# Optimization experiments

Measured on AMD Instinct MI355X. Metric: run time of the kernel, lower is better.

## Reference

```python
import jax, jax.numpy as jnp
from jax import lax

D_MODEL = 1024
BATCH = 4
SEQ = 8192
DEPTH = 1
DEC_BATCH = 16
DEC_SEQ = 32
PAST_LEN = 2048

CHUNK = 64
EPS = 1e-6
ROPE_BASE = 10000.0
H_RET = 4
W_RET = D_MODEL // 2
DH_RET = W_RET // H_RET
H_ML = 4
W_ML = D_MODEL // 2
DH_ML = W_ML // H_ML
CONV_W = 4
PEER_HEADS = 8
N_KEYS = 128
N_EXPERTS = N_KEYS * N_KEYS
PEER_TOPK = 16
PEER_DQ = 256
PEER_DQ_HALF = PEER_DQ // 2
PEER_BLOCK = 256
D_PLE = 256
N_IN = 4 * W_RET + 3 * W_ML + 2 * H_ML + 2 * D_MODEL


def rmsnorm(x, g):
    xf = x.astype(jnp.float32)
    y = xf * lax.rsqrt(jnp.mean(xf * xf, axis=-1, keepdims=True) + EPS)
    return (y * g.astype(jnp.float32)).astype(x.dtype)


def head_rmsnorm(y, g):
    B, T, H, d = y.shape
    y = y * lax.rsqrt(jnp.mean(y * y, axis=-1, keepdims=True) + EPS)
    return y.reshape(B, T, H * d) * g.astype(jnp.float32)


def rope(x, pos):
    half = x.shape[-1] // 2
    inv = ROPE_BASE ** (-jnp.arange(half, dtype=jnp.float32) / half)
    ang = pos.astype(jnp.float32)[:, None] * inv[None, :]
    cos = jnp.cos(ang)[None, :, None, :]
    sin = jnp.sin(ang)[None, :, None, :]
    x1, x2 = x[..., :half], x[..., half:]
    return jnp.concatenate([x1 * cos - x2 * sin, x1 * sin + x2 * cos], axis=-1)


def split_cols(z):
    sizes = (W_RET, W_RET, W_RET, W_RET, W_ML, W_ML, W_ML, H_ML, H_ML, D_MODEL, D_MODEL)
    out = []
    off = 0
    for s in sizes:
        out.append(z[..., off:off + s])
        off += s
    return out


def causal_conv(x, buf, w, b):
    T = x.shape[1]
    xp = jnp.concatenate([buf, x], axis=1)
    y = b + xp[:, 0:T] * w[0]
    for j in range(1, CONV_W):
        y = y + xp[:, j:j + T] * w[j]
    return y, xp[:, T:]


def retention_chunkwise(q, k, v, s0):
    B, T, H, dk = q.shape
    dv = v.shape[-1]
    L = min(CHUNK, T)
    nc = T // L
    to_c = lambda t: t.reshape(B, nc, L, H, t.shape[-1]).transpose(0, 3, 1, 2, 4)
    q, k, v = to_c(q), to_c(k), to_c(v)
    lg = jnp.log1p(-jnp.exp2(-5.0 - jnp.arange(H, dtype=jnp.float32)))
    idx = jnp.arange(L, dtype=jnp.float32)
    diff = idx[:, None] - idx[None, :]
    dmask = jnp.where(diff >= 0, jnp.exp(lg[:, None, None] * jnp.maximum(diff, 0.0)), 0.0)
    scores = jnp.einsum('bhcid,bhcsd->bhcis', q, k) * dmask[None, :, None]
    o = jnp.einsum('bhcis,bhcse->bhcie', scores, v)
    w_end = jnp.exp(lg[:, None] * (L - 1 - idx)[None, :])
    ds = jnp.einsum('bhcsd,bhcse->bhcde', k * w_end[None, :, None, :, None], v)
    g_chunk = jnp.exp(lg * L)[None, :, None, None]

    def step(s, ds_c):
        return g_chunk * s + ds_c, s

    s_fin, s_prev = lax.scan(step, s0, jnp.moveaxis(ds, 2, 0))
    s_prev = jnp.moveaxis(s_prev, 0, 2)
    w_read = jnp.exp(lg[:, None] * (idx + 1.0)[None, :])
    o = o + jnp.einsum('bhcid,bhcde->bhcie', q * w_read[None, :, None, :, None], s_prev)
    return o.transpose(0, 2, 3, 1, 4).reshape(B, T, H, dv), s_fin


def mlstm_chunkwise(q, k, v, ig, fg, c0, n0, m0):
    B, T, H, dk = q.shape
    L = min(CHUNK, T)
    nc = T // L
    to_c = lambda t: t.reshape(B, nc, L, H, t.shape[-1]).transpose(1, 0, 3, 2, 4)
    to_cg = lambda t: t.reshape(B, nc, L, H).transpose(1, 0, 3, 2)
    causal = jnp.tril(jnp.ones((L, L), dtype=bool))

    def step(carry, xs):
        c, n, m = carry
        qc, kc, vc, ic, lfc = xs
        F = jnp.cumsum(lfc, axis=-1)
        log_d = jnp.where(causal, ic[..., None, :] + F[..., :, None] - F[..., None, :], -jnp.inf)
        inter = m[..., None] + F
        m_t = jnp.maximum(inter, jnp.max(log_d, axis=-1))
        dw = jnp.exp(log_d - m_t[..., None])
        a = jnp.exp(inter - m_t)
        s = jnp.einsum('bhid,bhsd->bhis', qc, kc) * dw
        num = jnp.einsum('bhis,bhse->bhie', s, vc) + a[..., None] * jnp.einsum('bhid,bhde->bhie', qc, c)
        den = jnp.sum(s, axis=-1) + a * jnp.einsum('bhid,bhd->bhi', qc, n)
        hc = num / jnp.maximum(jnp.abs(den), jnp.exp(-m_t))[..., None]
        m_new = m_t[..., -1]
        w_end = jnp.exp(ic + F[..., -1:] - F - m_new[..., None])
        a_end = jnp.exp(m + F[..., -1] - m_new)
        kw = kc * w_end[..., None]
        c_new = a_end[..., None, None] * c + jnp.einsum('bhsd,bhse->bhde', kw, vc)
        n_new = a_end[..., None] * n + jnp.sum(kw, axis=-2)
        return (c_new, n_new, m_new), hc

    logf = jax.nn.log_sigmoid(fg)
    (c, n, m), h = lax.scan(step, (c0, n0, m0), (to_c(q), to_c(k), to_c(v), to_cg(ig), to_cg(logf)))
    h = h.transpose(1, 0, 3, 2, 4).reshape(B, T, H, -1)
    return h, c, n, m


def peer_ffn(h, w_pq, peer_keys, peer_u, peer_v):
    B, T, D = h.shape
    n = B * T
    nb = -(-n // PEER_BLOCK)
    flat = jnp.pad(h.reshape(n, D), ((0, nb * PEER_BLOCK - n), (0, 0)))

    def one_block(xb):
        q = (xb @ w_pq).reshape(PEER_BLOCK, PEER_HEADS, 2, PEER_DQ_HALF)
        s = jnp.einsum('tnhd,nhkd->tnhk', q, peer_keys).astype(jnp.float32)
        s1, i1 = lax.top_k(s[:, :, 0], PEER_TOPK)
        s2, i2 = lax.top_k(s[:, :, 1], PEER_TOPK)
        cand = (s1[..., :, None] + s2[..., None, :]).reshape(PEER_BLOCK, PEER_HEADS, PEER_TOPK * PEER_TOPK)
        sc, ci = lax.top_k(cand, PEER_TOPK)
        e = (jnp.take_along_axis(i1, ci // PEER_TOPK, axis=-1) * N_KEYS
             + jnp.take_along_axis(i2, ci % PEER_TOPK, axis=-1))
        g = jax.nn.softmax(sc, axis=-1)
        act = jax.nn.gelu(jnp.einsum('td,tnkd->tnk', xb, peer_u[e]).astype(jnp.float32), approximate=False)
        return jnp.einsum('tnk,tnkd->td', (g * act).astype(xb.dtype), peer_v[e])

    out = lax.map(one_block, flat.reshape(nb, PEER_BLOCK, D))
    return out.reshape(nb * PEER_BLOCK, D)[:n].reshape(B, T, D)


def hybrid_layer(x, p, pos, s_ret, c_ml, n_ml, m_ml, conv_buf,
                 g_mix, w_in, g_ret_gn, w_mq, w_mk, conv_w, conv_b, b_i, b_f, g_ml_gn, w_skip,
                 w_up_r, w_up_m, w_out, g_ffn, w_pq, peer_keys, peer_u, peer_v, g_ple, w_pg, w_ple):
    B, T, _ = x.shape
    f32 = jnp.float32
    dt = x.dtype
    h = rmsnorm(x, g_mix)
    z = h @ w_in
    q_r, k_r, v_r, gt_r, xm, v_m, o_m, i_m, f_m, gate_r, gate_m = split_cols(z)
    heads = lambda t, H: t.astype(f32).reshape(B, T, H, -1)
    q_r = rope(heads(q_r, H_RET), pos)
    k_r = rope(heads(k_r, H_RET), pos) * (DH_RET ** -0.5)
    o_ret, s_ret_new = retention_chunkwise(q_r, k_r, heads(v_r, H_RET), s_ret.astype(f32))
    y_r = jax.nn.silu(gt_r.astype(f32)) * head_rmsnorm(o_ret, g_ret_gn)
    xc, conv_new = causal_conv(xm, conv_buf.astype(dt), conv_w, conv_b)
    c = jax.nn.silu(xc.astype(f32))
    ch = c.reshape(B, T, H_ML, DH_ML)
    q_m = jnp.einsum('bthd,hde->bthe', ch, w_mq.astype(f32))
    k_m = jnp.einsum('bthd,hde->bthe', ch, w_mk.astype(f32)) * (DH_ML ** -0.5)
    ig = i_m.astype(f32) + b_i.astype(f32)
    fg = f_m.astype(f32) + b_f.astype(f32)
    h_m, c_new, n_new, m_new = mlstm_chunkwise(q_m, k_m, heads(v_m, H_ML), ig, fg,
                                               c_ml.astype(f32), n_ml.astype(f32), m_ml.astype(f32))
    y_m = jax.nn.sigmoid(o_m.astype(f32)) * (head_rmsnorm(h_m, g_ml_gn) + w_skip.astype(f32) * c)
    merged = (jax.nn.sigmoid(gate_r) * (y_r.astype(dt) @ w_up_r)
              + jax.nn.sigmoid(gate_m) * (y_m.astype(dt) @ w_up_m))
    x = x + merged @ w_out
    x = x + peer_ffn(rmsnorm(x, g_ffn), w_pq, peer_keys, peer_u, peer_v)
    x = x + (p @ w_ple) * jax.nn.sigmoid(rmsnorm(x, g_ple) @ w_pg)
    return x, s_ret_new, c_new, n_new, m_new, conv_new


def setup_inputs(seed: int = 0) -> dict:
    key = jax.random.key(seed)
    ks = jax.random.split(key, 32)
    f32 = jnp.float32
    nrm = lambda k, shape, scale: scale * jax.random.normal(k, shape, f32)
    gain = lambda k, shape: 1.0 + 0.05 * jax.random.normal(k, shape, f32)
    return {
        "x_prompt": nrm(ks[0], (BATCH, SEQ, D_MODEL), 1.0),
        "x_sample": nrm(ks[1], (DEC_BATCH, DEC_SEQ, D_MODEL), 1.0),
        "p_prompt": nrm(ks[2], (DEPTH, BATCH, SEQ, D_PLE), 1.0),
        "p_sample": nrm(ks[3], (DEPTH, DEC_BATCH, DEC_SEQ, D_PLE), 1.0),
        "state_ret": nrm(ks[4], (DEPTH, DEC_BATCH, H_RET, DH_RET, DH_RET), 0.5),
        "state_mlstm_C": nrm(ks[5], (DEPTH, DEC_BATCH, H_ML, DH_ML, DH_ML), 0.3),
        "state_mlstm_n": nrm(ks[6], (DEPTH, DEC_BATCH, H_ML, DH_ML), 0.3),
        "state_mlstm_m": nrm(ks[7], (DEPTH, DEC_BATCH, H_ML), 1.0),
        "state_conv": nrm(ks[8], (DEPTH, DEC_BATCH, CONV_W - 1, W_ML), 1.0),
        "g_mix": gain(ks[9], (DEPTH, D_MODEL)),
        "w_in": nrm(ks[10], (DEPTH, D_MODEL, N_IN), D_MODEL ** -0.5),
        "g_ret_gn": gain(ks[11], (DEPTH, W_RET)),
        "w_mq": nrm(ks[12], (DEPTH, H_ML, DH_ML, DH_ML), DH_ML ** -0.5),
        "w_mk": nrm(ks[13], (DEPTH, H_ML, DH_ML, DH_ML), DH_ML ** -0.5),
        "conv_w": nrm(ks[14], (DEPTH, CONV_W, W_ML), CONV_W ** -0.5),
        "conv_b": nrm(ks[15], (DEPTH, W_ML), 0.02),
        "b_i": nrm(ks[16], (DEPTH, H_ML), 0.1),
        "b_f": jnp.linspace(3.0, 6.0, H_ML, dtype=f32)[None, :] + nrm(ks[17], (DEPTH, H_ML), 0.1),
        "g_ml_gn": gain(ks[18], (DEPTH, W_ML)),
        "w_skip": gain(ks[19], (DEPTH, W_ML)),
        "w_up_r": nrm(ks[20], (DEPTH, W_RET, D_MODEL), W_RET ** -0.5),
        "w_up_m": nrm(ks[21], (DEPTH, W_ML, D_MODEL), W_ML ** -0.5),
        "w_out": nrm(ks[22], (DEPTH, D_MODEL, D_MODEL), D_MODEL ** -0.5),
        "g_ffn": gain(ks[23], (DEPTH, D_MODEL)),
        "w_pq": nrm(ks[24], (DEPTH, D_MODEL, PEER_HEADS * PEER_DQ), D_MODEL ** -0.5),
        "peer_keys": nrm(ks[25], (DEPTH, PEER_HEADS, 2, N_KEYS, PEER_DQ_HALF), PEER_DQ_HALF ** -0.5),
        "peer_u": nrm(ks[26], (DEPTH, N_EXPERTS, D_MODEL), D_MODEL ** -0.5),
        "peer_v": nrm(ks[27], (DEPTH, N_EXPERTS, D_MODEL), 0.1),
        "g_ple": gain(ks[28], (DEPTH, D_MODEL)),
        "w_pg": nrm(ks[29], (DEPTH, D_MODEL, D_MODEL), D_MODEL ** -0.5),
        "w_ple": nrm(ks[30], (DEPTH, D_PLE, D_MODEL), D_PLE ** -0.5),
        "g_final": gain(ks[31], (D_MODEL,)),
    }


def reference(x_prompt, x_sample, p_prompt, p_sample, state_ret, state_mlstm_C, state_mlstm_n,
# ... rest of the reference not shown
```

## Files before the change

### kernel.hip

```cpp
#include <hip/hip_runtime.h>
#include <hip/hip_cooperative_groups.h>
#include <cstdio>
namespace cg = cooperative_groups;

typedef unsigned short bfu;
typedef __attribute__((ext_vector_type(8))) short bf16x8;
typedef __attribute__((ext_vector_type(16))) float f32x16;

#define MT 33280
#define MP 32768
#define NTHREADS 256
#define EPS 1e-6f

struct Params {
  const float *xp, *xs, *pp, *ps, *st_ret, *st_C, *st_n, *st_m, *st_conv, *g_mix, *w_in, *g_ret_gn, *w_mq,
      *w_mk, *conv_w, *conv_b, *b_i, *b_f, *g_ml_gn, *w_skip, *w_up_r, *w_up_m, *w_out, *g_ffn, *w_pq,
      *peer_keys, *peer_u, *peer_v, *g_ple, *w_pg, *w_ple, *g_final;
  float* out;
  char* ws;
};

constexpr size_t O_WT_IN = 0;
constexpr size_t O_WT_UPR = O_WT_IN + 5632ull * 1024 * 2;
constexpr size_t O_WT_UPM = O_WT_UPR + 1024ull * 512 * 2;
constexpr size_t O_WT_OUT = O_WT_UPM + 1024ull * 512 * 2;
constexpr size_t O_WT_PQ = O_WT_OUT + 1024ull * 1024 * 2;
constexpr size_t O_WT_PG = O_WT_PQ + 2048ull * 1024 * 2;
constexpr size_t O_WT_PLE = O_WT_PG + 1024ull * 1024 * 2;
constexpr size_t O_KEYS = O_WT_PLE + 1024ull * 256 * 2;
constexpr size_t O_WT_MQ = O_KEYS + 16ull * 128 * 128 * 2;
constexpr size_t O_WT_MK = O_WT_MQ + 4ull * 128 * 128 * 2;
constexpr size_t O_COS = O_WT_MK + 4ull * 128 * 128 * 2;
constexpr size_t O_SIN = O_COS + 8192ull * 64 * 4;
constexpr size_t O_FQ = O_SIN + 8192ull * 64 * 4;
constexpr size_t O_UQ = O_FQ + (size_t)MT * 16;
constexpr size_t O_CMQ = O_UQ + (size_t)MT * 16;
constexpr size_t O_FL = O_CMQ + (size_t)MT * 16;
constexpr size_t O_UC = O_FL + 16384;
constexpr size_t O_AEND = O_UC + 16384;
constexpr size_t O_MCS = O_AEND + 16384;
constexpr size_t O_DN = O_MCS + 16384;
constexpr size_t O_DSS = O_DN + 2112ull * 128 * 4;
constexpr size_t O_GPRE = O_DSS + 2ull * 64 * 16384 * 2;
constexpr size_t O_BAR = O_GPRE + (size_t)MT * 32;
constexpr size_t O_SMALL_END = O_BAR + 16384;
constexpr size_t SLOT0 = 40ull << 20;
constexpr size_t USZ = (size_t)MT * 512 * 2;
static_assert(O_SMALL_END <= SLOT0, "small region overflow");
#define SLOT(i) (SLOT0 + (size_t)(i) * USZ)
constexpr size_t SB_T = 16ull * 128 * 8192;

constexpr size_t OO_Y = 0;
constexpr size_t OO_RETP = (size_t)MT * 1024;
constexpr size_t OO_CP = OO_RETP + 262144;
constexpr size_t OO_NP = OO_CP + 262144;
constexpr size_t OO_MP = OO_NP + 2048;
constexpr size_t OO_CONVP = OO_MP + 16;
constexpr size_t OO_RETS = OO_CONVP + 6144;
constexpr size_t OO_CS = OO_RETS + 1048576;
constexpr size_t OO_NS = OO_CS + 1048576;
constexpr size_t OO_MS = OO_NS + 8192;
constexpr size_t OO_CONVS = OO_MS + 64;

constexpr int SMEM_BYTES = 81152;

__device__ __forceinline__ bfu f2bf(float f) {
  unsigned u = __float_as_uint(f);
  u += 0x7fffu + ((u >> 16) & 1u);
  return (bfu)(u >> 16);
}
__device__ __forceinline__ float bf2f(bfu b) { return __uint_as_float(((unsigned)b) << 16); }
__device__ __forceinline__ unsigned pack2(float a, float b) { return (unsigned)f2bf(a) | ((unsigned)f2bf(b) << 16); }
__device__ __forceinline__ void unpack8(uint4 v, float* f) {
  f[0] = bf2f(v.x & 0xffff); f[1] = bf2f(v.x >> 16); f[2] = bf2f(v.y & 0xffff); f[3] = bf2f(v.y >> 16);
  f[4] = bf2f(v.z & 0xffff); f[5] = bf2f(v.z >> 16); f[6] = bf2f(v.w & 0xffff); f[7] = bf2f(v.w >> 16);
}
__device__ __forceinline__ uint4 pack8(const float* f) {
  uint4 o; o.x = pack2(f[0], f[1]); o.y = pack2(f[2], f[3]); o.z = pack2(f[4], f[5]); o.w = pack2(f[6], f[7]);
  return o;
}
__device__ __forceinline__ float wave_sum(float v) {
#pragma unroll
  for (int o = 32; o > 0; o >>= 1) v += __shfl_xor(v, o);
  return v;
}
__device__ __forceinline__ float wave_max(float v) {
#pragma unroll
  for (int o = 32; o > 0; o >>= 1) v = fmaxf(v, __shfl_xor(v, o));
  return v;
}
__device__ __forceinline__ float dpp_ror_add(float s, const int ctrl_sel) {
  int v = __float_as_int(s);
  int t;
  if (ctrl_sel == 8) t = __builtin_amdgcn_update_dpp(0, v, 0x128, 0xf, 0xf, false);
  else if (ctrl_sel == 4) t = __builtin_amdgcn_update_dpp(0, v, 0x124, 0xf, 0xf, false);
  else if (ctrl_sel == 2) t = __builtin_amdgcn_update_dpp(0, v, 0x122, 0xf, 0xf, false);
  else t = __builtin_amdgcn_update_dpp(0, v, 0x121, 0xf, 0xf, false);
  return s + __int_as_float(t);
}
__device__ __forceinline__ float reduce4(float p0, float p1, float p2, float p3) {
  auto r = __builtin_amdgcn_permlane32_swap(__float_as_int(p0), __float_as_int(p2), false, false);
  float sA = __int_as_float(r[0]) + __int_as_float(r[1]);
  r = __builtin_amdgcn_permlane32_swap(__float_as_int(p1), __float_as_int(p3), false, false);
  float sB = __int_as_float(r[0]) + __int_as_float(r[1]);
  r = __builtin_amdgcn_permlane16_swap(__float_as_int(sA), __float_as_int(sB), false, false);
  float s = __int_as_float(r[0]) + __int_as_float(r[1]);
  s = dpp_ror_add(s, 8); s = dpp_ror_add(s, 4); s = dpp_ror_add(s, 2); s = dpp_ror_add(s, 1);
  return s;
}
__device__ __forceinline__ float sigmoidf_(float x) { return 1.f / (1.f + __expf(-x)); }
__device__ __forceinline__ const float* xrow(const Params& P, int r) {
  return r < MP ? P.xp + (size_t)r * 1024 : P.xs + (size_t)(r - MP) * 1024;
}


#define XB_TMO      128
#define XB_XCNT(j)  (256  + 64 * (j))
#define XB_XSUB(j)  (1280 + 64 * (j))
#define XB_XGEN(j)  (2304 + 64 * (j))
#define XB_TOP      3328
#define XB_TOPGEN   3392
#define XCD_BAR_WORDS 3456
#define XB_SPIN_CAP (1u << 22)
#define LAS __attribute__((address_space(3)))
__device__ __forceinline__ unsigned xb_ld(unsigned* p) { return __hip_atomic_load(p, __ATOMIC_RELAXED, __HIP_MEMORY_SCOPE_AGENT); }
__device__ __forceinline__ unsigned xb_add(unsigned* p, unsigned v) { return __hip_atomic_fetch_add(p, v, __ATOMIC_RELAXED, __HIP_MEMORY_SCOPE_AGENT); }
__device__ __forceinline__ unsigned xb_xcc_id() { return (unsigned)__builtin_amdgcn_s_getreg((3 << 11) | 20) & 0xFu; }
#define XB_SPIN(cond, bar) do { unsigned _sp = 0; while (cond) { __builtin_amdgcn_s_sleep(1); \
    if ((++_sp & 255u) == 0u) { if (xb_ld(&(bar)[XB_TMO])) break; if (_sp > XB_SPIN_CAP) { atomicAdd(&(bar)[XB_TMO], 1u); break; } } } } while (0)
struct XcdBarrier { unsigned* bar; unsigned x; volatile LAS unsigned* st; };
__device__ __forceinline__ XcdBarrier xcd_barrier_post(unsigned* bar, volatile LAS unsigned* st) {
  XcdBarrier b; b.bar = bar; b.x = xb_xcc_id(); b.st = st;
  if (threadIdx.x == 0) (void)xb_add(&bar[XB_XCNT(b.x)], 1u);
  return b;
}
__device__ __forceinline__ void xcd_barrier_complete(unsigned* bar, unsigned x, unsigned& nloc, unsigned& nx) {
  const unsigned G = gridDim.x * gridDim.y * gridDim.z;
  unsigned sum, cnt, mine, sp = 0u;
  for (;;) {
    sum = 0u; cnt = 0u; mine = 0u;
#pragma unroll
    for (unsigned j = 0; j < 16; ++j) { const unsigned c = xb_ld(&bar[XB_XCNT(j)]); sum += c; cnt += (c > 0u) ? 1u : 0u; mine = (j == x) ? c : mine; }
    if (sum == G) break;
    __builtin_amdgcn_s_sleep(1);
    if ((++sp & 255u) == 0u) { if (xb_ld(&bar[XB_TMO])) break; if (sp > XB_SPIN_CAP) { atomicAdd(&bar[XB_TMO], 1u); break; } }
  }
  nloc = mine > 0u ? mine : 1u; nx = cnt > 0u ? cnt : 1u;
}
__device__ __forceinline__ void xcd_barrier(const XcdBarrier& b) {
  asm volatile("s_waitcnt vmcnt(0)" ::: "memory");
  __syncthreads();
  if (threadIdx.x == 0) {
    unsigned* bar = b.bar;
    __builtin_amdgcn_s_waitcnt(0);
    unsigned nloc = b.st[0], nx = b.st[1];
    if (nloc == 0u) { xcd_barrier_complete(bar, b.x, nloc, nx); b.st[0] = nloc; b.st[1] = nx; }
    const unsigned old = xb_add(&bar[XB_XSUB(b.x)], 1u);
    const unsigned gen = old / nloc;
    if (old + 1u == (gen + 1u) * nloc) {
      __builtin_amdgcn_fence(__ATOMIC_RELEASE, "agent");
      asm volatile("s_waitcnt vmcnt(0)" ::: "memory");
      const unsigned og = xb_add(&bar[XB_TOP], 1u);
      const unsigned tg = og / nx;
      if (og + 1u == (tg + 1u) * nx) xb_add(&bar[XB_TOPGEN], 1u);
      else XB_SPIN(xb_ld(&bar[XB_TOPGEN]) == tg, bar);
      __builtin_amdgcn_fence(__ATOMIC_ACQUIRE, "agent");
      xb_add(&bar[XB_XGEN(b.x)], 1u);
      asm volatile("s_waitcnt vmcnt(0)" ::: "memory");
    } else {
      XB_SPIN(xb_ld(&bar[XB_XGEN(b.x)]) == gen, bar);
      __builtin_amdgcn_fence(__ATOMIC_ACQUIRE, "agent");
      asm volatile("s_waitcnt vmcnt(0)" ::: "memory");
    }
  }
  __syncthreads();
}

__device__ __forceinline__ void gemm_acc(f32x16 (&acc)[2][2], const bfu* __restrict__ A, int lda,
                                         const bfu* __restrict__ Bt, int ldb, int K, bfu* sA, bfu* sB) {
  const int tid = threadIdx.x, lane = tid & 63, w = tid >> 6, wm = w & 1, wn = w >> 1;
  const int lr = tid >> 3, lkc = (tid & 7) * 8;
  const bfu* Ap = A + (size_t)lr * lda + lkc;
  const bfu* Bp = Bt + (size_t)lr * ldb + lkc;
  const size_t a32 = (size_t)32 * lda, b32 = (size_t)32 * ldb;
  uint4 ra0, ra1, ra2, ra3, rb0, rb1, rb2, rb3;
#define GLOAD(k)                                                                  \
  ra0 = *(const uint4*)(Ap + (k)); ra1 = *(const uint4*)(Ap + a32 + (k));         \
  ra2 = *(const uint4*)(Ap + 2 * a32 + (k)); ra3 = *(const uint4*)(Ap + 3 * a32 + (k)); \
  rb0 = *(const uint4*)(Bp + (k)); rb1 = *(const uint4*)(Bp + b32 + (k));         \
  rb2 = *(const uint4*)(Bp + 2 * b32 + (k)); rb3 = *(const uint4*)(Bp + 3 * b32 + (k));
  GLOAD(0)
  bfu* sAp = sA + lr * 72 + lkc;
  bfu* sBp = sB + lr * 72 + lkc;
  constexpr int BUF = 2 * 128 * 72;
  __syncthreads();
  *(uint4*)(sAp) = ra0; *(uint4*)(sAp + 32 * 72) = ra1; *(uint4*)(sAp + 64 * 72) = ra2; *(uint4*)(sAp + 96 * 72) = ra3;
  *(uint4*)(sBp) = rb0; *(uint4*)(sBp + 32 * 72) = rb1; *(uint4*)(sBp + 64 * 72) = rb2; *(uint4*)(sBp + 96 * 72) = rb3;
  __syncthreads();
  if (64 < K) { GLOAD(64) }
  int cur = 0;
  for (int k0 = 0; k0 < K; k0 += 64) {
    const bfu* cA = sA + cur * BUF;
    const bfu* cB = sB + cur * BUF;
#pragma unroll
    for (int ks = 0; ks < 4; ++ks) {
      bf16x8 af[2], bfr[2];
#pragma unroll
      for (int mi = 0; mi < 2; ++mi)
        af[mi] = *(const bf16x8*)(cA + (wm * 64 + mi * 32 + (lane & 31)) * 72 + ks * 16 + (lane >> 5) * 8);
#pragma unroll
      for (int ni = 0; ni < 2; ++ni)
        bfr[ni] = *(const bf16x8*)(cB + (wn * 32 + ni * 64 + (lane & 31)) * 72 + ks * 16 + (lane >> 5) * 8);
#pragma unroll
      for (int mi = 0; mi < 2; ++mi)
#pragma unroll
        for (int ni = 0; ni < 2; ++ni)
          acc[mi][ni] = __builtin_amdgcn_mfma_f32_32x32x16_bf16(af[mi], bfr[ni], acc[mi][ni], 0, 0, 0);
    }
    if (k0 + 64 < K) {
      bfu* nA = sAp + (cur ^ 1) * BUF;
      bfu* nB = sBp + (cur ^ 1) * BUF;
      *(uint4*)(nA) = ra0; *(uint4*)(nA + 32 * 72) = ra1; *(uint4*)(nA + 64 * 72) = ra2; *(uint4*)(nA + 96 * 72) = ra3;
      *(uint4*)(nB) = rb0; *(uint4*)(nB + 32 * 72) = rb1; *(uint4*)(nB + 64 * 72) = rb2; *(uint4*)(nB + 96 * 72) = rb3;
      __syncthreads();
      if (k0 + 128 < K) { GLOAD(k0 + 128) }
      cur ^= 1;
    }
  }
}
__device__ __forceinline__ void zero_acc(f32x16 (&acc)[2][2]) {
#pragma unroll
  for (int a = 0; a < 2; ++a)
#pragma unroll
    for (int b = 0; b < 2; ++b)
#pragma unroll
      for (int i = 0; i < 16; ++i) acc[a][b][i] = 0.f;
}
#define EPI_BEGIN                                                      \
  const int e_lane = threadIdx.x & 63, e_w = threadIdx.x >> 6;         \
  const int e_wm = e_w & 1, e_wn = e_w >> 1;                            \
  const int cl = e_wn * 32 + (e_lane & 31);                             \
  _Pragma("unroll") for (int mi = 0; mi < 2; ++mi)                      \
  _Pragma("unroll") for (int q = 0; q < 4; ++q) {                       \
    const int r0 = e_wm * 64 + mi * 32 + q * 8 + 4 * (e_lane >> 5);
#define EPI_END }

#define ST_LD 136
#define ST32_LD 132
__device__ __forceinline__ void copyout_bf16(const bfu* sT, bfu* dst, int ld) {
  const int tid = threadIdx.x;
#pragma unroll
  for (int i = 0; i < 8; ++i) {
    int id = tid + i * 256, row = id >> 4, c8 = (id & 15) * 8;
    *(uint4*)(dst + (size_t)row * ld + c8) = *(const uint4*)(sT + row * ST_LD + c8);
  }
}
__device__ __forceinline__ void stage_rm(bfu* sT, const f32x16 (&acc)[2][2], float sc) {
  EPI_BEGIN
#pragma unroll
    for (int j = 0; j < 4; ++j) {
      sT[(r0 + j) * ST_LD + cl] = f2bf(acc[mi][0][q * 4 + j] * sc);
      sT[(r0 + j) * ST_LD + cl + 64] = f2bf(acc[mi][1][q * 4 + j] * sc);
    }
  EPI_END
}

__device__ __forceinline__ void tile_map(int L, int nM, int nN, int& pm, int& pn) {
  const int nwg = nM * nN;
  const int q = nwg >> 3, r = nwg & 7, xcd = L & 7, off = L >> 3;
  int wgid = (xcd < r ? xcd * (q + 1) : r * (q + 1) + (xcd - r) * q) + off;
  const int nig = 8 * nN, gid = wgid / nig, fm = gid * 8;
  const int gsz = (nM - fm) < 8 ? (nM - fm) : 8;
  pm = fm + (wgid % nig) % gsz;
  pn = (wgid % nig) / gsz;
}
__device__ void transpose_w(const float* __restrict__ src, int K, int N, int src_ld, bfu* __restrict__ dst,
                            int remap, int gtid, int gstride) {
  int total = N * (K / 8);
  for (int i = gtid; i < total; i += gstride) {
    int n = i % N, kg = i / N;
    int col = (remap && n >= 3584) ? n + 8 : n;
    float v[8];
#pragma unroll
    for (int j = 0; j < 8; ++j) v[j] = src[(size_t)(kg * 8 + j) * src_ld + col];
    uint4 o;
    o.x = pack2(v[0], v[1]); o.y = pack2(v[2], v[3]); o.z = pack2(v[4], v[5]); o.w = pack2(v[6], v[7]);
    *(uint4*)(dst + (size_t)n * K + kg * 8) = o;
  }
}
__device__ void transpose_w_lds(const float* __restrict__ src, int K, int N, int src_ld, bfu* __restrict__ dst,
                                int remap, float* st, int boff) {
  const int tid = threadIdx.x;
  const int tilesN = N >> 6, ntile = (K >> 6) * tilesN;
  for (int t = (int)((blockIdx.x + gridDim.x - (boff % gridDim.x)) % gridDim.x); t < ntile; t += gridDim.x) {
    const int kt = t / tilesN, nt = t - kt * tilesN;
    {
      const int row = tid >> 2, c16 = (tid & 3) * 16;
      const int n0 = nt * 64 + c16;
      const int col = (remap && n0 >= 3584) ? n0 + 8 : n0;
      const float* sp = src + (size_t)(kt * 64 + row) * src_ld + col;
#pragma unroll
      for (int j = 0; j < 4; ++j) {
        float4 v = *(const float4*)(sp + j * 4);
        float* d = st + row * 65 + c16 + j * 4;
        d[0] = v.x; d[1] = v.y; d[2] = v.z; d[3] = v.w;
      }
    }
    __syncthreads();
    {
      const int n = tid >> 2, kc = (tid & 3) * 16;
#pragma unroll
      for (int hf = 0; hf < 2; ++hf) {
        float f[8];
#pragma unroll
        for (int j = 0; j < 8; ++j) f[j] = st[(kc + hf * 8 + j) * 65 + n];
        uint4 o;
        o.x = pack2(f[0], f[1]); o.y = pack2(f[2], f[3]); o.z = pack2(f[4], f[5]); o.w = pack2(f[6], f[7]);
        *(uint4*)(dst + (size_t)(nt * 64 + n) * K + kt * 64 + kc + hf * 8) = o;
      }
    }
    __syncthreads();
  }
}
__device__ void convert_bf(const float* __restrict__ src, bfu* __restrict__ dst, size_t n8, int gtid, int gstride) {
  for (size_t i = gtid; i < n8; i += gstride) {
    float4 a = *(const float4*)(src + i * 8), b = *(const float4*)(src + i * 8 + 4);
    uint4 o;
    o.x = pack2(a.x, a.y); o.y = pack2(a.z, a.w); o.z = pack2(b.x, b.y); o.w = pack2(b.z, b.w);
    *(uint4*)(dst + i * 8) = o;
  }
}

__device__ void prep_rows(const Params& P) {
  const int lane = threadIdx.x & 63, w = threadIdx.x >> 6;
  bfu* hbuf = (bfu*)(P.ws + SLOT(0));
  float* gpre = (float*)(P.ws + O_GPRE);
  for (int r = blockIdx.x * 4 + w; r < MT; r += gridDim.x * 4) {
    const float* xr = xrow(P, r);
    float4 v[4];
    float ss = 0.f;
#pragma unroll
    for (int i = 0; i < 4; ++i) {
      v[i] = *(const float4*)(xr + i * 256 + lane * 4);
      ss += v[i].x * v[i].x + v[i].y * v[i].y + v[i].z * v[i].z + v[i].w * v[i].w;
    }
    ss = wave_sum(ss);
    float rstd = rsqrtf(ss * (1.f / 1024.f) + EPS);
    float ga[8];
#pragma unroll
    for (int j = 0; j < 8; ++j) ga[j] = 0.f;
#pragma unroll
    for (int i = 0; i < 4; ++i) {
      float4 g = *(const float4*)(P.g_mix + i * 256 + lane * 4);
      float hv[4] = {v[i].x * rstd * g.x, v[i].y * rstd * g.y, v[i].z * rstd * g.z, v[i].w * rstd * g.w};
      uint2 o; o.x = pack2(hv[0], hv[1]); o.y = pack2(hv[2], hv[3]);
      *(uint2*)(hbuf + (size_t)r * 1024 + i * 256 + lane * 4) = o;
#pragma unroll
      for (int j = 0; j < 4; ++j) {
        const float* wr = P.w_in + (size_t)(i * 256 + lane * 4 + j) * 5640 + 3584;
        float4 w0 = *(const float4*)wr, w1 = *(const float4*)(wr + 4);
        ga[0] += hv[j] * w0.x; ga[1] += hv[j] * w0.y; ga[2] += hv[j] * w0.z; ga[3] += hv[j] * w0.w;
        ga[4] += hv[j] * w1.x; ga[5] += hv[j] * w1.y; ga[6] += hv[j] * w1.z; ga[7] += hv[j] * w1.w;
      }
    }
    float si = reduce4(ga[0], ga[1], ga[2], ga[3]);
    float sf = reduce4(ga[4], ga[5], ga[6], ga[7]);
    if ((lane & 15) == 0) {
      int k = lane >> 4;
      gpre[(size_t)r * 8 + k] = si + P.b_i[k];
      gpre[(size_t)r * 8 + 4 + k] = sf + P.b_f[k];
    }
  }
}
__device__ void gate_scan(const Params& P) {
  const int lane = threadIdx.x & 63, w = threadIdx.x >> 6;
  const float* gpre = (const float*)(P.ws + O_GPRE);
  for (int item = blockIdx.x * 4 + w; item < 528 * 4; item += gridDim.x * 4) {
    int tile = item >> 2, h = item & 3;
    int row0, L;
    if (tile < 512) { row0 = tile * 64; L = 64; } else { row0 = MP + (tile - 512) * 32; L = 32; }
    const int s = lane;
    bool valid = s < L;
    float ig = valid ? gpre[(size_t)(row0 + s) * 8 + h] : -INFINITY;
    float fg = valid ? gpre[(size_t)(row0 + s) * 8 + 4 + h] : 0.f;
    float lf = valid ? (fminf(fg, 0.f) - log1pf(__expf(-fabsf(fg)))) : 0.f;
    float F = lf;
#pragma unroll
    for (int o = 1; o < 64; o <<= 1) { float t = __shfl_up(F, o); if (lane >= o) F += t; }
    float u = valid ? ig - F : -INFINITY;
    float cm = u;
#pragma unroll
    for (int o = 1; o < 64; o <<= 1) { float t = __shfl_up(cm, o); if (lane >= o) cm = fmaxf(cm, t); }
    if (valid) {
      size_t gi = (size_t)(row0 + s) * 4 + h;
      ((float*)(P.ws + O_FQ))[gi] = F;
      ((float*)(P.ws + O_UQ))[gi] = u;
      ((float*)(P.ws + O_CMQ))[gi] = cm;
      if (s == L - 1) {
        ((float*)(P.ws + O_FL))[tile * 4 + h] = F;
        ((float*)(P.ws + O_UC))[tile * 4 + h] = cm;
      }
    }
  }
}

__device__ void phase_prep(const Params& P, char* smem) {
  const int gtid = blockIdx.x * NTHREADS + threadIdx.x, gstride = gridDim.x * NTHREADS;
  prep_rows(P);
  transpose_w_lds(P.w_in, 1024, 5632, 5640, (bfu*)(P.ws + O_WT_IN), 1, (float*)smem, 0);
  transpose_w_lds(P.w_up_r, 512, 1024, 1024, (bfu*)(P.ws + O_WT_UPR), 0, (float*)smem, 1408);
  transpose_w_lds(P.w_up_m, 512, 1024, 1024, (bfu*)(P.ws + O_WT_UPM), 0, (float*)smem, 1536);
  transpose_w_lds(P.w_out, 1024, 1024, 1024, (bfu*)(P.ws + O_WT_OUT), 0, (float*)smem, 1664);
  transpose_w_lds(P.w_pq, 1024, 2048, 2048, (bfu*)(P.ws + O_WT_PQ), 0, (float*)smem, 1920);
  transpose_w_lds(P.w_pg, 1024, 1024, 1024, (bfu*)(P.ws + O_WT_PG), 0, (float*)smem, 2432);
  transpose_w_lds(P.w_ple, 256, 1024, 1024, (bfu*)(P.ws + O_WT_PLE), 0, (float*)smem, 2688);
  for (int h = 0; h < 4; ++h) {
    transpose_w_lds(P.w_mq + h * 16384, 128, 128, 128, (bfu*)(P.ws + O_WT_MQ) + h * 16384, 0, (float*)smem, 2752 + h * 8);
    transpose_w_lds(P.w_mk + h * 16384, 128, 128, 128, (bfu*)(P.ws + O_WT_MK) + h * 16384, 0, (float*)smem, 2756 + h * 8);
  }
  convert_bf(P.peer_keys, (bfu*)(P.ws + O_KEYS), 16 * 128 * 128 / 8, gtid, gstride);
  float* ct = (float*)(P.ws + O_COS); float* st = (float*)(P.ws + O_SIN);
  for (int i = gtid; i < 8192 * 64; i += gstride) {
    int pos = i >> 6, j = i & 63;
    float inv = exp2f(-(float)j * (13.287712379549449f / 64.f));
    float angf = (float)pos * inv;
    double a = (double)angf;
    double k = rint(a * 0.15915494309189535);
    float r = (float)(a - k * 6.283185307179586);
    ct[i] = __cosf(r); st[i] = __sinf(r);
  }
}

__device__ void phase_gemm1(const Params& P, char* smem) {
  bfu* sA = (bfu*)smem; bfu* sB = sA + 128 * 72;
  const bfu* hbuf = (const bfu*)(P.ws + SLOT(0));
  const bfu* wt = (const bfu*)(P.ws + O_WT_IN);
  const float* ct = (const float*)(P.ws + O_COS); const float* stb = (const float*)(P.ws + O_SIN);
  for (int t = blockIdx.x; t < 260 * 44; t += gridDim.x) {
    int mt, nt; tile_map(t, 260, 44, mt, nt);
    f32x16 acc[2][2]; zero_acc(acc);
    gemm_acc(acc, hbuf + (size_t)mt * 128 * 1024, 1024, wt + (size_t)nt * 128 * 1024, 1024, 1024, sA, sB);
    const int rbase = mt * 128;
    const bool prompt = rbase < MP;
    int region = nt >> 2, hh = nt & 3;
    bfu* sT = (bfu*)smem;
    __syncthreads();
    if (region <= 1) {
      float sc = region == 1 ? 0.08838834764831845f : 1.f;
      EPI_BEGIN
#pragma unroll
        for (int j = 0; j < 4; ++j) {
          int rr = rbase + r0 + j;
          int pos = prompt ? (rr & 8191) : 2048 + ((rr - MP) & 31);
          float c = ct[pos * 64 + cl], sn = stb[pos * 64 + cl];
          float a = acc[mi][0][q * 4 + j], b = acc[mi][1][q * 4 + j];
          sT[(r0 + j) * ST_LD + cl] = f2bf((a * c - b * sn) * sc);
          sT[(r0 + j) * ST_LD + cl + 64] = f2bf((a * sn + b * c) * sc);
        }
      EPI_END
      __syncthreads();
      copyout_bf16(sT, (bfu*)(P.ws + SLOT(2 + region)) + (size_t)rbase * 512 + hh * 128, 512);
    } else if (region == 2 || region == 5) {
      EPI_BEGIN
        uint2 va, vb;
        va.x = pack2(acc[mi][0][q * 4 + 0], acc[mi][0][q * 4 + 1]); va.y = pack2(acc[mi][0][q * 4 + 2], acc[mi][0][q * 4 + 3]);
        vb.x = pack2(acc[mi][1][q * 4 + 0], acc[mi][1][q * 4 + 1]); vb.y = pack2(acc[mi][1][q * 4 + 2], acc[mi][1][q * 4 + 3]);
        *(uint2*)(sT + cl * ST_LD + r0) = va;
        *(uint2*)(sT + (cl + 64) * ST_LD + r0) = vb;
      EPI_END
      __syncthreads();
      bfu* dst = (bfu*)(P.ws + SLOT(region == 2 ? 4 : 7));
#pragma unroll
      for (int i = 0; i < 8; ++i) {
        int id = threadIdx.x + i * 256, e = id >> 4, c8 = (id & 15) * 8;
        size_t o;
        if (prompt) { int bb = rbase >> 13, tt = (rbase & 8191) + c8; o = ((size_t)((bb * 4 + hh) * 128 + e)) * 8192 + tt; }
        else { int rs = rbase - MP + c8, bb = rs >> 5, tt = rs & 31; o = SB_T + ((size_t)((bb * 4 + hh) * 128 + e)) * 32 + tt; }
        *(uint4*)(dst + o) = *(const uint4*)(sT + e * ST_LD + c8);
      }
    } else if (region == 3 || region == 4 || region == 6) {
      stage_rm(sT, acc, 1.f);
      __syncthreads();
      copyout_bf16(sT, (bfu*)(P.ws + SLOT(region == 3 ? 5 : (region == 4 ? 6 : 8))) + (size_t)rbase * 512 + hh * 128, 512);
    } else {
      int gi = nt - 28;
      stage_rm(sT, acc, 1.f);
      __syncthreads();
      copyout_bf16(sT, (bfu*)(P.ws + SLOT(gi < 8 ? 9 : 11)) + (size_t)rbase * 1024 + (gi & 7) * 128, 1024);
    }
  }
}

__device__ void phase_conv(const Params& P) {
  const int gtid = blockIdx.x * NTHREADS + threadIdx.x, gstride = gridDim.x * NTHREADS;
  const bfu* xm = (const bfu*)(P.ws + SLOT(6));
  bfu* cb = (bfu*)(P.ws + SLOT(0));
  for (int i = gtid; i < MT * 64; i += gstride) {
    int r = i >> 6, c0 = (i & 63) * 8;
    int t, T, bb; bool prompt = r < MP;
    if (prompt) { bb = r >> 13; t = r & 8191; T = 8192; } else { int rs = r - MP; bb = rs >> 5; t = rs & 31; T = 32; }
    float y[8];
#pragma unroll
    for (int j = 0; j < 8; ++j) y[j] = P.conv_b[c0 + j];
#pragma unroll
    for (int k = 0; k < 4; ++k) {
      int tt = t - 3 + k;
      float xv[8];
      if (tt >= 0) {
        uint4 v = *(const uint4*)(xm + (size_t)(r - 3 + k) * 512 + c0);
        xv[0] = bf2f(v.x & 0xffff); xv[1] = bf2f(v.x >> 16); xv[2] = bf2f(v.y & 0xffff); xv[3] = bf2f(v.y >> 16);
        xv[4] = bf2f(v.z & 0xffff); xv[5] = bf2f(v.z >> 16); xv[6] = bf2f(v.w & 0xffff); xv[7] = bf2f(v.w >> 16);
      } else if (!prompt) {
        const float* sp = P.st_conv + (size_t)(bb * 3 + (tt + 3)) * 512 + c0;
#pragma unroll
        for (int j = 0; j < 8; ++j) xv[j] = sp[j];
      } else {
#pragma unroll
        for (int j = 0; j < 8; ++j) xv[j] = 0.f;
      }
#pragma unroll
      for (int j = 0; j < 8; ++j) y[j] += xv[j] * P.conv_w[k * 512 + c0 + j];
    }
    if (t >= T - 3) {
      uint4 v = *(const uint4*)(xm + (size_t)r * 512 + c0);
      float* dst = (prompt ? P.out + OO_CONVP : P.out + OO_CONVS) + (size_t)(bb * 3 + (t - (T - 3))) * 512 + c0;
      dst[0] = bf2f(v.x & 0xffff); dst[1] = bf2f(v.x >> 16); dst[2] = bf2f(v.y & 0xffff); dst[3] = bf2f(v.y >> 16);
      dst[4] = bf2f(v.z & 0xffff); dst[5] = bf2f(v.z >> 16); dst[6] = bf2f(v.w & 0xffff); dst[7] = bf2f(v.w >> 16);
    }
    uint4 o;
#pragma unroll
    for (int j = 0; j < 8; ++j) y[j] = y[j] * sigmoidf_(y[j]);
    o.x = pack2(y[0], y[1]); o.y = pack2(y[2], y[3]); o.z = pack2(y[4], y[5]); o.w = pack2(y[6], y[7]);
// ... 877 lines not shown
```

Measured before the change: 3.329 ms.

## Use direct global-to-LDS loads with XOR-swizzled layout in GEMM mainloop

The GEMM inner loop now stages tiles through global_load_lds so data goes straight from global memory to LDS. This drops the register round-trip and the explicit LDS stores. The padded 72-element row layout is replaced by a 128-byte row layout with an XOR swizzle on the 16-byte chunk index, which avoids bank conflicts on the MFMA fragment reads. Synchronisation changes to a vmcnt wait plus a barrier at the top of each k-step, so the next stage is issued before computing on the current one. Risks include the new wait/barrier placement and the 64 KB of double-buffered LDS, which must fit the existing allocation. LAS and the sB buffer now depend on definitions elsewhere.

```diff
diff --git a/kernel.hip b/kernel.hip
--- a/kernel.hip
+++ b/kernel.hip
@@ -177,57 +177,51 @@
 }
 
 __device__ __forceinline__ void gemm_acc(f32x16 (&acc)[2][2], const bfu* __restrict__ A, int lda,
-                                         const bfu* __restrict__ Bt, int ldb, int K, bfu* sA, bfu* sB) {
+                                         const bfu* __restrict__ Bt, int ldb, int K, bfu* sA, bfu*  ) {
   const int tid = threadIdx.x, lane = tid & 63, w = tid >> 6, wm = w & 1, wn = w >> 1;
-  const int lr = tid >> 3, lkc = (tid & 7) * 8;
-  const bfu* Ap = A + (size_t)lr * lda + lkc;
-  const bfu* Bp = Bt + (size_t)lr * ldb + lkc;
+  const int lr = tid >> 3;
+  const int kc = ((tid & 7) ^ ((tid >> 4) & 7)) * 8;
+  const bfu* Ap = A + (size_t)lr * lda + kc;
+  const bfu* Bp = Bt + (size_t)lr * ldb + kc;
   const size_t a32 = (size_t)32 * lda, b32 = (size_t)32 * ldb;
-  uint4 ra0, ra1, ra2, ra3, rb0, rb1, rb2, rb3;
-#define GLOAD(k)                                                                  \
-  ra0 = *(const uint4*)(Ap + (k)); ra1 = *(const uint4*)(Ap + a32 + (k));         \
-  ra2 = *(const uint4*)(Ap + 2 * a32 + (k)); ra3 = *(const uint4*)(Ap + 3 * a32 + (k)); \
-  rb0 = *(const uint4*)(Bp + (k)); rb1 = *(const uint4*)(Bp + b32 + (k));         \
-  rb2 = *(const uint4*)(Bp + 2 * b32 + (k)); rb3 = *(const uint4*)(Bp + 3 * b32 + (k));
-  GLOAD(0)
-  bfu* sAp = sA + lr * 72 + lkc;
-  bfu* sBp = sB + lr * 72 + lkc;
-  constexpr int BUF = 2 * 128 * 72;
+  char* sbase = (char*)sA;
+  char* ldst = sbase + tid * 16;
+#define GISSUE(stage, k)                                                                                       \
+  _Pragma("unroll") for (int i_ = 0; i_ < 4; ++i_) {                                                           \
+    __builtin_amdgcn_global_load_lds((const unsigned*)(Ap + i_ * a32 + (k)),                                   \
+                                     (LAS unsigned*)(ldst + (stage) * 32768 + i_ * 4096), 16, 0, 0);           \
+    __builtin_amdgcn_global_load_lds((const unsigned*)(Bp + i_ * b32 + (k)),                                   \
+                                     (LAS unsigned*)(ldst + (stage) * 32768 + 16384 + i_ * 4096), 16, 0, 0);   \
+  }
+  const int sw = (lane >> 1) & 7, hh = lane >> 5;
+  const int rowA = (wm * 64 + (lane & 31)) * 128, rowB = (wn * 32 + (lane & 31)) * 128;
   __syncthreads();
-  *(uint4*)(sAp) = ra0; *(uint4*)(sAp + 32 * 72) = ra1; *(uint4*)(sAp + 64 * 72) = ra2; *(uint4*)(sAp + 96 * 72) = ra3;
-  *(uint4*)(sBp) = rb0; *(uint4*)(sBp + 32 * 72) = rb1; *(uint4*)(sBp + 64 * 72) = rb2; *(uint4*)(sBp + 96 * 72) = rb3;
-  __syncthreads();
-  if (64 < K) { GLOAD(64) }
+  GISSUE(0, 0)
   int cur = 0;
   for (int k0 = 0; k0 < K; k0 += 64) {
-    const bfu* cA = sA + cur * BUF;
-    const bfu* cB = sB + cur * BUF;
+    asm volatile("s_waitcnt vmcnt(0)" ::: "memory");
+    __syncthreads();
+    if (k0 + 64 < K) { GISSUE(cur ^ 1, k0 + 64) }
+    const char* cA = sbase + cur * 32768;
+    const char* cB = cA + 16384;
 #pragma unroll
     for (int ks = 0; ks < 4; ++ks) {
+      const int pos = ((2 * ks + hh) ^ sw) * 16;
       bf16x8 af[2], bfr[2];
 #pragma unroll
-      for (int mi = 0; mi < 2; ++mi)
-        af[mi] = *(const bf16x8*)(cA + (wm * 64 + mi * 32 + (lane & 31)) * 72 + ks * 16 + (lane >> 5) * 8);
-#pragma unroll
-      for (int ni = 0; ni < 2; ++ni)
-        bfr[ni] = *(const bf16x8*)(cB + (wn * 32 + ni * 64 + (lane & 31)) * 72 + ks * 16 + (lane >> 5) * 8);
+      for (int mi = 0; mi < 2; ++mi) af[mi] = *(const bf16x8*)(cA + rowA + mi * 32 * 128 + pos);
+#pragma unroll
+      for (int ni = 0; ni < 2; ++ni) bfr[ni] = *(const bf16x8*)(cB + rowB + ni * 64 * 128 + pos);
 #pragma unroll
       for (int mi = 0; mi < 2; ++mi)
 #pragma unroll
         for (int ni = 0; ni < 2; ++ni)
           acc[mi][ni] = __builtin_amdgcn_mfma_f32_32x32x16_bf16(af[mi], bfr[ni], acc[mi][ni], 0, 0, 0);
     }
-    if (k0 + 64 < K) {
-      bfu* nA = sAp + (cur ^ 1) * BUF;
-      bfu* nB = sBp + (cur ^ 1) * BUF;
-      *(uint4*)(nA) = ra0; *(uint4*)(nA + 32 * 72) = ra1; *(uint4*)(nA + 64 * 72) = ra2; *(uint4*)(nA + 96 * 72) = ra3;
-      *(uint4*)(nB) = rb0; *(uint4*)(nB + 32 * 72) = rb1; *(uint4*)(nB + 64 * 72) = rb2; *(uint4*)(nB + 96 * 72) = rb3;
-      __syncthreads();
-      if (k0 + 128 < K) { GLOAD(k0 + 128) }
-      cur ^= 1;
-    }
-  }
-}
+    cur ^= 1;
+  }
+}
+#define gemm_acc1 gemm_acc
 __device__ __forceinline__ void zero_acc(f32x16 (&acc)[2][2]) {
 #pragma unroll
   for (int a = 0; a < 2; ++a)
```

Measured after the change: 3.256 ms. -2.2%, faster.
